# Kernel optimization log

Measured on AMD Instinct MI355X. Metric: run time of the kernel, lower is better.

Reference implementation:

```python
import math
import jax
import jax.numpy as jnp
from jax import lax
import numpy as np

D_MODEL = 1024
BATCH = 2
SEQ = 16384
DEPTH = 4

GRID_W = 64
CTX_LEN = 256
BLK = 128
WINDOW = 128
N_BRANCH = 4
BRANCH_W = D_MODEL // 4
D_FF = 4 * D_MODEL
ROPE_BASE = 10000.0
NEG_INF = -1e30
A_HEADS = 4
A_DQK = BRANCH_W // (2 * A_HEADS)
A_DV = BRANCH_W // A_HEADS
B_HEADS = 4
B_D = BRANCH_W // B_HEADS
B_LORA_W = 64
B_LORA_A = 64
B_LORA_G = 128
B_GN_EPS = 64e-5
C_HEADS = 4
C_DK = BRANCH_W // (2 * C_HEADS)
C_DV = BRANCH_W // C_HEADS
D_QHEADS = 4
D_KVHEADS = 2
D_D = BRANCH_W // D_QHEADS

A_COLS = (A_HEADS * 2 * A_DQK, A_HEADS * 2 * A_DQK, A_HEADS * A_DV)
B_COLS = (BRANCH_W, BRANCH_W, BRANCH_W, B_LORA_W, B_LORA_W, B_LORA_A, B_LORA_A, B_LORA_G)
C_COLS = (C_HEADS * C_DK, C_HEADS * C_DK, C_HEADS * C_DV, BRANCH_W)
D_COLS = (D_QHEADS * D_D, D_KVHEADS * D_D, D_KVHEADS * D_D)
GROUP_COLS = (sum(A_COLS), sum(B_COLS), sum(C_COLS), sum(D_COLS), N_BRANCH * D_MODEL)
W_IN_COLS = sum(GROUP_COLS)


def split_cols(x, sizes):
    return jnp.split(x, np.cumsum(sizes)[:-1].tolist(), axis=-1)


def rms_norm(x, g, eps=1e-6):
    xf = x.astype(jnp.float32)
    y = xf * lax.rsqrt(jnp.mean(xf * xf, axis=-1, keepdims=True) + eps)
    return (y * g.astype(jnp.float32)).astype(x.dtype)


def head_norm(x, g, b=None, eps=1e-5, center=True):
    xf = x.astype(jnp.float32)
    if center:
        xf = xf - jnp.mean(xf, axis=-1, keepdims=True)
    y = xf * lax.rsqrt(jnp.mean(xf * xf, axis=-1, keepdims=True) + eps)
    y = y.reshape(x.shape[:-2] + (-1,)) * g.astype(jnp.float32)
    if b is not None:
        y = y + b.astype(jnp.float32)
    return y.astype(x.dtype)


def rope_angles(pos, dim):
    inv_freq = ROPE_BASE ** (-jnp.arange(dim // 2, dtype=jnp.float32) / (dim // 2))
    return pos[:, None] * inv_freq[None, :]


def axial_rope_angles(rows, head_dim):
    row = jnp.repeat(jnp.arange(rows, dtype=jnp.float32), GRID_W)
    col = jnp.tile(jnp.arange(GRID_W, dtype=jnp.float32), rows)
    return rope_angles(row, head_dim // 2), rope_angles(col, head_dim // 2)


def rotate_half(x):
    x1, x2 = jnp.split(x, 2, axis=-1)
    return jnp.concatenate([-x2, x1], axis=-1)


def apply_rope(x, ang):
    full = jnp.concatenate([ang, ang], axis=-1)
    shp = (ang.shape[0],) + (1,) * (x.ndim - 3) + (full.shape[-1],)
    cos = jnp.cos(full).reshape(shp).astype(x.dtype)
    sin = jnp.sin(full).reshape(shp).astype(x.dtype)
    return x * cos + rotate_half(x) * sin


def apply_axial_rope(x, ang_r, ang_c):
    xr, xc = jnp.split(x, 2, axis=-1)
    return jnp.concatenate([apply_rope(xr, ang_r), apply_rope(xc, ang_c)], axis=-1)


def centred_shift(x):
    z = jnp.zeros_like(x[:, :1])
    prev = jnp.concatenate([z, x[:, :-1]], axis=1)
    nxt = jnp.concatenate([x[:, 1:], z], axis=1)
    return 0.5 * (prev + nxt)


def diff_attention(cols_l, cols_x, p, ang_r, ang_c, layer_idx, ctx_out):
    def heads(cols):
        q, k, v = split_cols(cols, A_COLS)
        sh = cols.shape[:2]
        return (q.reshape(sh + (A_HEADS, 2, A_DQK)), k.reshape(sh + (A_HEADS, 2, A_DQK)),
                v.reshape(sh + (A_HEADS, A_DV)))
    ql, kl, vl = heads(cols_l)
    qx, kx, vx = heads(cols_x)
    ql = apply_axial_rope(ql, ang_r, ang_c)
    kl = apply_axial_rope(kl, ang_r, ang_c)
    lam_init = 0.8 - 0.6 * math.exp(-0.3 * layer_idx)
    lq = p['diff_lam_q'].astype(jnp.float32)
    lk = p['diff_lam_k'].astype(jnp.float32)
    lam = jnp.exp(jnp.sum(lq[0] * lk[0])) - jnp.exp(jnp.sum(lq[1] * lk[1])) + lam_init
    scale = A_DQK ** -0.5

    def attend(q, k, v):
        s = jnp.einsum('bqhcd,bkhcd->bhcqk', q, k).astype(jnp.float32) * scale
        pr = jax.nn.softmax(s, axis=-1)
        wgt = (pr[:, :, 0] - lam * pr[:, :, 1]).astype(v.dtype)
        return jnp.einsum('bhqk,bkhd->bqhd', wgt, v)

    B, S = cols_l.shape[:2]
    nb = S // BLK
    k_all = jnp.concatenate([kx, kl], axis=1)
    v_all = jnp.concatenate([vx, vl], axis=1)
    q_blocks = jnp.swapaxes(ql.reshape(B, nb, BLK, A_HEADS, 2, A_DQK), 0, 1)
    o_blocks = lax.map(lambda qb: attend(qb, k_all, v_all), q_blocks)
    o_l = jnp.swapaxes(o_blocks, 0, 1).reshape(B, S, A_HEADS, A_DV)

    def finish(o):
        return head_norm(o, p['diff_subln'], center=False) * (1.0 - lam_init)
    y_l = finish(o_l)
    y_x = finish(attend(qx, kx, vx)) if ctx_out else None
    return y_l, y_x


def rwkv7_scan(r, w, k, v, kk, b, s0, reverse):
    tm = lambda t: jnp.moveaxis(t.astype(jnp.float32), 1, 0)

    def step(S, inp):
        rt, wt, kt, vt, kkt, bt = inp
        sa = jnp.einsum('bhvk,bhk->bhv', S, -kkt)
        S = S * wt[:, :, None, :] + sa[..., None] * bt[:, :, None, :] + vt[..., None] * kt[:, :, None, :]
        return S, jnp.einsum('bhvk,bhk->bhv', S, rt)

    S, y = lax.scan(step, s0, (tm(r), tm(w), tm(k), tm(v), tm(kk), tm(b)), reverse=reverse)
    return S, jnp.moveaxis(y, 0, 1)


def rwkv7_time_mix(cols_l, cols_x, p, ctx_out):
    hd = lambda t: t.reshape(t.shape[:-1] + (B_HEADS, B_D))

    def prep(cols):
        xs = cols + (centred_shift(cols) - cols) * p['rwkv_mu']
        r, k, v, wl_f, wl_b, al_f, al_b, gl = split_cols(xs, B_COLS)
        kk = hd(k * p['rwkv_kk'])
        kk = kk * lax.rsqrt(jnp.maximum(jnp.sum(kk * kk, axis=-1, keepdims=True), 1e-12))
        dirs = []
        for d, (wl, al) in enumerate(((wl_f, al_f), (wl_b, al_b))):
            w = -jax.nn.softplus(-(p['rwkv_w0'][d] + jnp.tanh(wl) @ p['rwkv_w2'][d])) - 0.5
            a = jax.nn.sigmoid(p['rwkv_a0'][d] + al @ p['rwkv_a2'][d])
            kd = k * (1.0 + (a - 1.0) * p['rwkv_ka'])
            dirs.append((hd(jnp.exp(-jnp.exp(w))), hd(kd), kk * hd(a)))
        return hd(r), hd(v), kk, gl, dirs

    rl, vl, kkl, gll, dirs_l = prep(cols_l)
    rx, vx, kkx, glx, dirs_x = prep(cols_x)
    s0 = jnp.zeros((cols_l.shape[0], B_HEADS, B_D, B_D), jnp.float32)
    outs_l, outs_x = [], []
    for d, rev in enumerate((False, True)):
        dec_x, kd_x, b_x = dirs_x[d]
        dec_l, kd_l, b_l = dirs_l[d]
        s_x, y_x = rwkv7_scan(rx, dec_x, kd_x, vx, kkx, b_x, s0, rev)
        _, y_l = rwkv7_scan(rl, dec_l, kd_l, vl, kkl, b_l, s_x, rev)
        outs_l.append((y_l, kd_l))
        outs_x.append((y_x, kd_x))

    def finish(outs, r, v, gl):
        y = head_norm(outs[0][0] + outs[1][0], p['rwkv_lnx_g'], p['rwkv_lnx_b'], eps=B_GN_EPS).astype(v.dtype)
        bonus = sum(jnp.sum(r * kd * p['rwkv_rk'], axis=-1, keepdims=True) * v for _, kd in outs)
        gate = jax.nn.sigmoid(gl) @ p['rwkv_g2']
        return (y + bonus.reshape(y.shape)) * gate

    y_l = finish(outs_l, rl, vl, gll)
    y_x = finish(outs_x, rx, vx, glx) if ctx_out else None
    return y_l, y_x


def retention_chunkwise(q, k, v, log_g, s0):
    B, T, H, _ = q.shape
    n = T // BLK
    chunks = lambda t: jnp.swapaxes(t.astype(jnp.float32).reshape(B, n, BLK, H, t.shape[-1]), 0, 1)
    idx = jnp.arange(BLK, dtype=jnp.float32)
    rel = idx[:, None] - idx[None, :]
    dmat = jnp.where(rel[None] >= 0, jnp.exp(jnp.maximum(rel, 0.0)[None] * log_g[:, None, None]), 0.0)
    q_dec = jnp.exp((idx[:, None] + 1.0) * log_g[None, :])
    k_dec = jnp.exp((BLK - 1.0 - idx[:, None]) * log_g[None, :])
    c_dec = jnp.exp(BLK * log_g)

    def step(S, blk):
        qc, kc, vc = blk
        sc = jnp.einsum('bihd,bjhd->bhij', qc, kc) * dmat[None]
        o = jnp.einsum('bhij,bjhe->bihe', sc, vc) + jnp.einsum('bihd,bhde->bihe', qc * q_dec[None, :, :, None], S)
        S = S * c_dec[None, :, None, None] + jnp.einsum('bjhd,bjhe->bhde', kc * k_dec[None, :, :, None], vc)
        return S, o

    S, o = lax.scan(step, s0, (chunks(q), chunks(k), chunks(v)))
    return S, jnp.swapaxes(o, 0, 1).reshape(B, T, H, v.shape[-1])


def retention(cols_l, cols_x, p, ang, ctx_out):
    def heads(cols):
        q, k, v, g = split_cols(cols, C_COLS)
        sh = cols.shape[:2]
        return (q.reshape(sh + (C_HEADS, C_DK)), k.reshape(sh + (C_HEADS, C_DK)) * (C_DK ** -0.5),
                v.reshape(sh + (C_HEADS, C_DV)), g)
    ql, kl, vl, gl = heads(cols_l)
    qx, kx, vx, gx = heads(cols_x)
    ql = apply_rope(ql, ang)
    kl = apply_rope(kl, ang)
    log_g = jax.nn.log_sigmoid(p['ret_decay'].astype(jnp.float32))
    s0 = jnp.zeros((cols_l.shape[0], C_HEADS, C_DK, C_DV), jnp.float32)
    flip = lambda t: t[:, ::-1]
    s_xf, o_xf = retention_chunkwise(qx, kx, vx, log_g[0], s0)
    _, o_lf = retention_chunkwise(ql, kl, vl, log_g[0], s_xf)
    s_xb, o_xb = retention_chunkwise(flip(qx), flip(kx), flip(vx), log_g[1], s0)
    _, o_lb = retention_chunkwise(flip(ql), flip(kl), flip(vl), log_g[1], s_xb)

    def finish(o, g):
        return head_norm(o, p['ret_gn']).astype(g.dtype) * jax.nn.silu(g)
    y_l = finish(o_lf + flip(o_lb), gl)
    y_x = finish(o_xf + flip(o_xb), gx) if ctx_out else None
    return y_l, y_x


def window_gqa(cols_l, cols_x, p, ang_r, ang_c, ctx_out):
    G = D_QHEADS // D_KVHEADS

    def heads(cols):
        q, k, v = split_cols(cols, D_COLS)
        sh = cols.shape[:2]
        return (q.reshape(sh + (D_QHEADS, D_D)), k.reshape(sh + (D_KVHEADS, D_D)),
                v.reshape(sh + (D_KVHEADS, D_D)))
    ql, kl, vl = heads(cols_l)
    qx, kx, vx = heads(cols_x)
    ql = apply_axial_rope(ql, ang_r, ang_c)
    kl = apply_axial_rope(kl, ang_r, ang_c)
    scale = D_D ** -0.5
    sink = p['win_sink'].astype(jnp.float32).reshape(D_KVHEADS, G)
    B, S = cols_l.shape[:2]
# ... rest of the reference not shown
```

## Files before the change

kernel.hip:

```cpp
#include <hip/hip_runtime.h>
#include <hip/hip_cooperative_groups.h>
#include <stdint.h>
#include <stdio.h>
namespace cg = cooperative_groups;

typedef unsigned short u16;
typedef __attribute__((ext_vector_type(8))) __bf16 bf8;
typedef __attribute__((ext_vector_type(2))) __bf16 bf2;
typedef __attribute__((ext_vector_type(2))) float f2;
typedef __attribute__((ext_vector_type(4))) float f4;
typedef __attribute__((ext_vector_type(16))) float f16;
typedef __attribute__((ext_vector_type(4))) unsigned u4;
typedef __attribute__((ext_vector_type(2))) unsigned u2;

#ifndef MULTI_LAUNCH
#define MULTI_LAUNCH 0
#endif

constexpr int DM = 1024, NB = 2, SEQ = 16384, CTX = 256, TT = SEQ + CTX, NR = NB * TT, DEPTH = 4;
constexpr int WINC = 7296, DFF = 4096;
constexpr int PACD = 2048, PCB = 1152;
constexpr size_t MiB = 1u << 20;
constexpr size_t OFF_CTXRES = 0, OFF_MOD = 2 * MiB, OFF_CTR = 2 * MiB + 512 * 1024, OFF_TAB = 3 * MiB, OFF_WA = 6 * MiB,
                 OFF_H = 25 * MiB, OFF_ACD = 90 * MiB, OFF_CB = 220 * MiB, OFF_SCAN = 294 * MiB, OFF_GB = 441 * MiB,
                 OFF_DS = 458 * MiB, OFF_SIN = 475 * MiB, OFF_WM = 484 * MiB,
                 OFF_M = OFF_SCAN, OFF_MO = OFF_CB, OFF_U = 90 * MiB, OFF_DN = 360 * MiB;
constexpr size_t ARR = (size_t)NR * 256;
constexpr float LOG2E = 1.4426950408889634f;
constexpr int LDT = 72;
constexpr int EPS = 132;
constexpr int SMEM_BYTES = 2 * 2 * 128 * LDT * 2 + 5376;

struct Params {
  const float *x, *c, *ctx, *c_ctx, *ada_w, *ada_b, *n_pre_mix, *n_post_mix, *n_pre_mlp, *n_post_mlp, *w_in,
      *lam_q, *lam_k, *subln, *mu, *w0, *w2, *a0, *a2, *g2, *rkk, *rka, *rrk, *lnx_g, *lnx_b, *ret_decay, *ret_gn,
      *win_sink, *w_branch, *w_out, *w_up, *w_down;
  float* out;
  unsigned char* ws;
};

__device__ __forceinline__ float bf2f(u16 h) { return __uint_as_float(((unsigned)h) << 16); }
__device__ __forceinline__ unsigned pk2(float a, float b) {
  bf2 r = __builtin_convertvector((f2){a, b}, bf2);
  return __builtin_bit_cast(unsigned, r);
}
__device__ __forceinline__ u16 f2bf(float a) { return (u16)(pk2(a, 0.f) & 0xffffu); }
__device__ __forceinline__ float lo16(unsigned x) { return __uint_as_float(x << 16); }
__device__ __forceinline__ float hi16(unsigned x) { return __uint_as_float(x & 0xffff0000u); }
__device__ __forceinline__ void store8(u16* dst, const float* v) {
  u4 o;
  o[0] = pk2(v[0], v[1]); o[1] = pk2(v[2], v[3]); o[2] = pk2(v[4], v[5]); o[3] = pk2(v[6], v[7]);
  *(u4*)dst = o;
}
__device__ __forceinline__ float wsum(float x) {
  x += __builtin_bit_cast(float, __builtin_amdgcn_update_dpp(0, __builtin_bit_cast(int, x), 0xB1, 0xF, 0xF, true));
  x += __builtin_bit_cast(float, __builtin_amdgcn_update_dpp(0, __builtin_bit_cast(int, x), 0x4E, 0xF, 0xF, true));
  x += __builtin_bit_cast(float, __builtin_amdgcn_update_dpp(0, __builtin_bit_cast(int, x), 0x141, 0xF, 0xF, true));
  x += __builtin_bit_cast(float, __builtin_amdgcn_update_dpp(0, __builtin_bit_cast(int, x), 0x140, 0xF, 0xF, true));
  x += __builtin_bit_cast(float, __builtin_amdgcn_update_dpp(0, __builtin_bit_cast(int, x), 0x142, 0xA, 0xF, false));
  x += __builtin_bit_cast(float, __builtin_amdgcn_update_dpp(0, __builtin_bit_cast(int, x), 0x143, 0xC, 0xF, false));
  return __builtin_bit_cast(float, __builtin_amdgcn_readlane(__builtin_bit_cast(int, x), 63));
}
__device__ __forceinline__ float xhalf_max(float v) {
  auto r = __builtin_amdgcn_permlane32_swap(__float_as_uint(v), __float_as_uint(v), false, false);
  return fmaxf(__uint_as_float(r[0]), __uint_as_float(r[1]));
}
__device__ __forceinline__ float xhalf_sum(float v) {
  auto r = __builtin_amdgcn_permlane32_swap(__float_as_uint(v), __float_as_uint(v), false, false);
  return __uint_as_float(r[0]) + __uint_as_float(r[1]);
}
__device__ __forceinline__ int ltid() { int t = threadIdx.x; asm volatile("" : "+v"(t)); return t; }
__device__ __forceinline__ float fexp2(float x) { return __builtin_amdgcn_exp2f(x); }
__device__ __forceinline__ float fsigmoid(float x) { return __builtin_amdgcn_rcpf(1.f + fexp2(-x * LOG2E)); }
__device__ __forceinline__ int swz23(int r) { return (r & 0x13) | ((r & 4) << 1) | ((r & 8) >> 1); }

__device__ __forceinline__ float* xrow(const Params& p, int row) {
  int b = row >= TT ? 1 : 0;
  int t = row - b * TT;
  if (t < CTX) return (float*)(p.ws + OFF_CTXRES) + (size_t)(b * CTX + t) * DM;
  return p.out + (size_t)(b * SEQ + t - CTX) * DM;
}
__device__ __forceinline__ const float* modrow(const Params& p, int layer, int row) {
  int b = row >= TT ? 1 : 0;
  int t = row - b * TT;
  int which = t < CTX ? 2 : b;
  return (const float*)(p.ws + OFF_MOD) + (size_t)(layer * 3 + which) * 6 * DM;
}

__device__ __forceinline__ bool gemm_tile_of(int k, int ntn, int& mt, int& nt) {
  const int x = blockIdx.x & 7, lb = blockIdx.x >> 3, nlb = gridDim.x >> 3;
  const int mstart = x * 32 + (x < 4 ? x : 4), mcount = 32 + (x < 4 ? 1 : 0);
  const int j = lb + k * nlb;
  if (j >= mcount * ntn) return false;
  int mg, rm, jj;
  if (j < 32 * ntn) { mg = j / (8 * ntn); rm = 8; jj = j - mg * 8 * ntn; }
  else { mg = 4; rm = 1; jj = j - 32 * ntn; }
  nt = jj / rm;
  mt = mstart + mg * 8 + (jj - nt * rm);
  return true;
}

template <int NI>
struct GemmPipe { u4 ra0[4], rb0[2 * NI], ra1[4], rb1[2 * NI]; };

template <int NI>
__device__ __forceinline__ void gemm_prefetch(GemmPipe<NI>& pp, const u16* __restrict__ A, int lda,
                                              const u16* __restrict__ B, int ldb) {
  const int tid = ltid();
  const int crow = tid >> 3, ckc = (tid & 7) * 8;
  const u16* Ap = A + (size_t)crow * lda + ckc;
  const u16* Bp = B + (size_t)crow * ldb + ckc;
  const size_t astep = (size_t)32 * lda, bstep = (size_t)32 * ldb;
#pragma unroll
  for (int i = 0; i < 4; i++) { pp.ra0[i] = *(const u4*)(Ap + i * astep); pp.ra1[i] = *(const u4*)(Ap + i * astep + 64); }
#pragma unroll
  for (int i = 0; i < 2 * NI; i++) { pp.rb0[i] = *(const u4*)(Bp + i * bstep); pp.rb1[i] = *(const u4*)(Bp + i * bstep + 64); }
}

template <int NI>
__device__ __forceinline__ void gemm_main(f16 (&acc)[2][NI], GemmPipe<NI>& pp, const u16* __restrict__ A, int lda,
                                          const u16* __restrict__ B, int ldb, int K, u16* sm) {
  const int tid = ltid(), lane = tid & 63, wid = tid >> 6, wm = wid >> 1, wn = wid & 1;
  const int r = lane & 31, hh = lane >> 5;
  u16* sa = sm;
  u16* sb = sm + 2 * 128 * LDT;
  const int nk = K >> 6;
  const int crow = tid >> 3, ckc = (tid & 7) * 8;
  const u16* Ap = A + (size_t)crow * lda + ckc;
  const u16* Bp = B + (size_t)crow * ldb + ckc;
  const size_t astep = (size_t)32 * lda, bstep = (size_t)32 * ldb;
  auto gload = [&](u4 (&ra)[4], u4 (&rb)[2 * NI], int kt) {
#pragma unroll
    for (int i = 0; i < 4; i++) ra[i] = *(const u4*)(Ap + i * astep + kt * 64);
#pragma unroll
    for (int i = 0; i < 2 * NI; i++) rb[i] = *(const u4*)(Bp + i * bstep + kt * 64);
  };
  auto swrite = [&](const u4 (&ra)[4], const u4 (&rb)[2 * NI], int buf) {
    const int nb = buf * 128 * LDT;
#pragma unroll
    for (int i = 0; i < 4; i++) *(u4*)(sa + nb + (crow + 32 * i) * LDT + ckc) = ra[i];
#pragma unroll
    for (int i = 0; i < 2 * NI; i++) *(u4*)(sb + nb + (crow + 32 * i) * LDT + ckc) = rb[i];
  };
  auto compute = [&](int buf) {
    const u16* a0 = sa + buf * 128 * LDT + (64 * wm + r) * LDT + 8 * hh;
    const u16* b0 = sb + buf * 128 * LDT + (32 * NI * wn + r) * LDT + 8 * hh;
#pragma unroll
    for (int s = 0; s < 4; s++) {
      bf8 af[2], bfr[NI];
#pragma unroll
      for (int mi = 0; mi < 2; mi++) af[mi] = *(const bf8*)(a0 + mi * 32 * LDT + 16 * s);
#pragma unroll
      for (int ni = 0; ni < NI; ni++) bfr[ni] = *(const bf8*)(b0 + ni * 32 * LDT + 16 * s);
#pragma unroll
      for (int mi = 0; mi < 2; mi++)
#pragma unroll
        for (int ni = 0; ni < NI; ni++)
          acc[mi][ni] = __builtin_amdgcn_mfma_f32_32x32x16_bf16(af[mi], bfr[ni], acc[mi][ni], 0, 0, 0);
    }
  };
  swrite(pp.ra0, pp.rb0, 0);
  __syncthreads();
  for (int kt = 0; kt < nk; kt += 2) {
    if (kt + 2 < nk) gload(pp.ra0, pp.rb0, kt + 2);
    compute(0);
    swrite(pp.ra1, pp.rb1, 1);
    __syncthreads();
    if (kt + 3 < nk) gload(pp.ra1, pp.rb1, kt + 3);
    compute(1);
    if (kt + 2 < nk) swrite(pp.ra0, pp.rb0, 0);
    __syncthreads();
  }
}

template <int NI, class F>
__device__ __forceinline__ void gemm_epi(f16 (&acc)[2][NI], float* ep, F&& f) {
  const int tid = ltid(), lane = tid & 63, wid = tid >> 6, wm = wid >> 1, wn = wid & 1;
  const int r = lane & 31, hh = lane >> 5;
#pragma unroll
  for (int mi = 0; mi < 2; mi++)
#pragma unroll
    for (int ni = 0; ni < NI; ni++)
#pragma unroll
      for (int i = 0; i < 16; i++) {
        int row = 64 * wm + 32 * mi + (i & 3) + 8 * (i >> 2) + 4 * hh;
        int col = 32 * NI * wn + 32 * ni + r;
        ep[row * EPS + col] = acc[mi][ni][i];
      }
  __syncthreads();
  constexpr int CG = 8 * NI;
  for (int u = tid; u < 128 * CG; u += 256) {
    int row = u / CG, c8 = (u % CG) * 8;
    f(row, c8, ep + row * EPS + c8);
  }
  __syncthreads();
}

template <int NI>
__device__ __forceinline__ void zero_acc(f16 (&acc)[2][NI]) {
#pragma unroll
  for (int mi = 0; mi < 2; mi++)
#pragma unroll
    for (int ni = 0; ni < NI; ni++)
#pragma unroll
      for (int i = 0; i < 16; i++) acc[mi][ni][i] = 0.f;
}

__device__ __forceinline__ void wconv_tile(const float* __restrict__ src, u16* __restrict__ dst, int K, int N, int idx, float* tl) {
  const int tid = ltid();
  const int ntn = N >> 6;
  const int kt = idx / ntn, nt = idx - kt * ntn;
  const int k0 = kt * 64, n0 = nt * 64;
  const int a = tid >> 6, bb = tid & 63;
  float wv[16];
#pragma unroll
  for (int i = 0; i < 16; i++) wv[i] = src[(size_t)(k0 + i * 4 + a) * N + n0 + bb];
#pragma unroll
  for (int i = 0; i < 16; i++) tl[(i * 4 + a) * 65 + bb] = wv[i];
  __syncthreads();
#pragma unroll 4
  for (int i = 0; i < 16; i++) {
    int n = i * 4 + a;
    dst[(size_t)(n0 + n) * K + k0 + bb] = f2bf(tl[bb * 65 + n]);
  }
  __syncthreads();
}

__device__ __forceinline__ void wconv_layer(const Params& p, int l, unsigned char* smem) {
  float* tl = (float*)smem;
  u16* winT = (u16*)(p.ws + OFF_WA);
  u16* wbrT = winT + (size_t)WINC * DM;
  u16* woutT = wbrT + (size_t)4 * DM * 256;
  u16* wupT = (u16*)(p.ws + OFF_WM);
  u16* wdnT = wupT + (size_t)DFF * DM;
  const int n0 = 1824, n1 = n0 + 256, n2 = n1 + 256, n3 = n2 + 1024, n4 = n3 + 1024;
  for (int it = blockIdx.x; it < n4; it += gridDim.x) {
    if (it < n0) wconv_tile(p.w_in + (size_t)l * DM * WINC, winT, DM, WINC, it, tl);
    else if (it < n1) {
      int j = it - n0, n = j >> 6;
      wconv_tile(p.w_branch + ((size_t)l * 4 + n) * 256 * DM, wbrT + (size_t)n * DM * 256, 256, DM, j & 63, tl);
    } else if (it < n2) wconv_tile(p.w_out + (size_t)l * DM * DM, woutT, DM, DM, it - n1, tl);
    else if (it < n3) wconv_tile(p.w_up + (size_t)l * DM * DFF, wupT, DM, DFF, it - n2, tl);
    else wconv_tile(p.w_down + (size_t)l * DFF * DM, wdnT, DFF, DM, it - n3, tl);
  }
}

__device__ __forceinline__ void phase_pro(const Params& p, unsigned char* smem) {
  const int tid = ltid(), lane = tid & 63, wid = tid >> 6;
  float* sil = (float*)smem;
  float* red = sil + 3 * DM;
  float* modv = (float*)(p.ws + OFF_MOD);
  for (int it = blockIdx.x; it < DEPTH * 96; it += gridDim.x) {
    int l = it / 96, cgp = it - l * 96;
    for (int i = tid; i < 3 * DM; i += 256) {
      int w = i >> 10, k = i & 1023;
      float v = w < 2 ? p.c[w * DM + k] : p.c_ctx[k];
      sil[i] = v * fsigmoid(v);
    }
    __syncthreads();
    const float* W = p.ada_w + (size_t)l * DM * 6 * DM + cgp * 64 + lane;
    float a0 = 0.f, a1 = 0.f, a2 = 0.f;
#pragma unroll 16
    for (int k = wid * 256; k < wid * 256 + 256; k++) {
      float w = W[(size_t)k * 6 * DM];
      a0 += sil[k] * w; a1 += sil[DM + k] * w; a2 += sil[2 * DM + k] * w;
    }
    red[(wid * 3 + 0) * 64 + lane] = a0; red[(wid * 3 + 1) * 64 + lane] = a1; red[(wid * 3 + 2) * 64 + lane] = a2;
    __syncthreads();
    if (tid < 192) {
      int w = tid >> 6;
      float s = red[(0 * 3 + w) * 64 + lane] + red[(1 * 3 + w) * 64 + lane] + red[(2 * 3 + w) * 64 + lane] + red[(3 * 3 + w) * 64 + lane];
      int col = cgp * 64 + lane;
      modv[(size_t)(l * 3 + w) * 6 * DM + col] = s + p.ada_b[(size_t)l * 6 * DM + col];
    }
    __syncthreads();
  }
  const size_t gtid = (size_t)blockIdx.x * 256 + tid, gsz = (size_t)gridDim.x * 256;
  {
    const f4* src = (const f4*)p.x; f4* dst = (f4*)p.out;
    for (size_t i = gtid; i < (size_t)NB * SEQ * DM / 4; i += gsz) dst[i] = src[i];
    const f4* s2 = (const f4*)p.ctx; f4* d2 = (f4*)(p.ws + OFF_CTXRES);
    for (size_t i = gtid; i < (size_t)NB * CTX * DM / 4; i += gsz) d2[i] = s2[i];
  }
  {
    f2* tabC = (f2*)(p.ws + OFF_TAB);
    f2* tabAr = tabC + 16384 * 16; f2* tabAc = tabAr + 256 * 8; f2* tabDr = tabAc + 64 * 8; f2* tabDc = tabDr + 256 * 16;
    const int total = 16384 * 16 + 256 * 8 + 64 * 8 + 256 * 16 + 64 * 16;
    for (size_t i = gtid; i < (size_t)total; i += gsz) {
      int e = (int)i; int pos, j, nf; f2* dst;
      if (e < 16384 * 16) { pos = e >> 4; j = e & 15; nf = 16; dst = tabC + e; }
      else if ((e -= 16384 * 16) < 256 * 8) { pos = e >> 3; j = e & 7; nf = 8; dst = tabAr + e; }
      else if ((e -= 256 * 8) < 64 * 8) { pos = e >> 3; j = e & 7; nf = 8; dst = tabAc + e; }
      else if ((e -= 64 * 8) < 256 * 16) { pos = e >> 4; j = e & 15; nf = 16; dst = tabDr + e; }
      else { e -= 256 * 16; pos = e >> 4; j = e & 15; nf = 16; dst = tabDc + e; }
      double base = nf == 8 ? 0.31622776601683794 : 0.5623413251903491;
      double f = 1.0;
      for (int q = 0; q < j; q++) f *= base;
      float inv = (float)f;
      float ang = (float)pos * inv;
      double rev = (double)ang * 0.15915494309189535;
      rev -= floor(rev);
      float rv = (float)rev;
      f2 cs; cs.x = __builtin_amdgcn_cosf(rv); cs.y = __builtin_amdgcn_sinf(rv);
      *dst = cs;
    }
  }
  wconv_layer(p, 0, smem);
}

__device__ __forceinline__ void phase_rows(const Params& p, int l, int mode) {
  const int tid = ltid(), lane = tid & 63, wid = __builtin_amdgcn_readfirstlane(tid >> 6);
  u16* H = (u16*)(p.ws + OFF_H);
  const u16* src = (const u16*)(p.ws + (mode == 1 ? OFF_MO : OFF_DN));
  for (int row = blockIdx.x * 4 + wid; row < NR; row += gridDim.x * 4) {
    float* xr = xrow(p, row);
    f4 xv[4];
#pragma unroll
    for (int i = 0; i < 4; i++) xv[i] = *(const f4*)(xr + lane * 4 + 256 * i);
    if (mode != 0) {
      const float* md = modrow(p, l, row);
      const float* gt = md + (mode == 1 ? 2 : 5) * DM;
      const float* gpost = (mode == 1 ? p.n_post_mix : p.n_post_mlp) + (size_t)l * DM;
      float mv[4][4]; float ss = 0.f;
// ... 1042 lines not shown
  auto tile_body = [&](int kt, u4 (&rkL)[2], u4 (&rvL)[2], u4 (&rkW)[2], u4 (&rvW)[2]) {
    if (kt + 2 < ntile) gload(rkL, rvL, kt + 2);
    const u16* Kb = sm + (kt & 1) * 2 * 64 * LDT;
    const u16* Vb = Kb + 64 * LDT;
    const bool first = kt == 0;
#pragma unroll
    for (int pl = 0; pl < 2; pl++) {
      u4 pb[2][2];
      f16 st[2];
#pragma unroll
      for (int kb = 0; kb < 2; kb++) {
#pragma unroll
        for (int i = 0; i < 16; i++) st[kb][i] = 0.f;
#pragma unroll
        for (int s = 0; s < 2; s++) {
          bf8 a = *(const bf8*)(Kb + (32 * kb + swz23(r)) * LDT + 32 * pl + 16 * s + 8 * hh);
          st[kb] = __builtin_amdgcn_mfma_f32_32x32x16_bf16(a, qf[pl][s], st[kb], 0, 0, 0);
        }
      }
      float mt = st[0][0];
#pragma unroll
      for (int i = 1; i < 16; i++) mt = fmaxf(mt, st[0][i]);
#pragma unroll
      for (int i = 0; i < 16; i++) mt = fmaxf(mt, st[1][i]);
      mt = xhalf_max(mt);
      if (first || __any(mt > m[pl] + 8.f)) {
        const float mn = first ? mt : fmaxf(m[pl], mt);
        const float al = first ? 1.f : fexp2(m[pl] - mn);
        m[pl] = mn; lsum[pl] *= al;
#pragma unroll
        for (int i = 0; i < 16; i++) { O[pl][0][i] *= al; O[pl][1][i] *= al; }
      }
      const float mm = m[pl];
      float ls = 0.f;
#pragma unroll
      for (int kb = 0; kb < 2; kb++) {
#pragma unroll
        for (int i = 0; i < 16; i++) { float e = fexp2(st[kb][i] - mm); st[kb][i] = e; ls += e; }
#pragma unroll
        for (int s = 0; s < 2; s++)
#pragma unroll
          for (int q = 0; q < 4; q++) pb[kb][s][q] = pk2(st[kb][8 * s + 2 * q], st[kb][8 * s + 2 * q + 1]);
      }
      lsum[pl] += ls;
#pragma unroll
      for (int dt = 0; dt < 2; dt++)
#pragma unroll
        for (int kb = 0; kb < 2; kb++)
#pragma unroll
          for (int s = 0; s < 2; s++) {
            bf8 a = *(const bf8*)(Vb + (32 * dt + r) * LDT + 32 * kb + 16 * s + 8 * hh);
            O[pl][dt] = __builtin_amdgcn_mfma_f32_32x32x16_bf16(a, __builtin_bit_cast(bf8, pb[kb][s]), O[pl][dt], 0, 0, 0);
          }
      __builtin_amdgcn_sched_barrier(0);
    }
    if (kt + 1 < ntile) swrite(rkW, rvW, (kt + 1) & 1);
    __syncthreads();
  };
  for (int kt = 0; kt < ntile; kt += 2) {
    tile_body(kt, rkA, rvA, rkB, rvB);
    tile_body(kt + 1, rkB, rvB, rkA, rvA);
  }
  const float lam_init = 0.8f - 0.6f * __expf(-0.3f * (float)l);
  float d0 = 0.f, d1 = 0.f;
  for (int i = 0; i < 32; i++) {
    d0 += p.lam_q[(l * 2 + 0) * 32 + i] * p.lam_k[(l * 2 + 0) * 32 + i];
    d1 += p.lam_q[(l * 2 + 1) * 32 + i] * p.lam_k[(l * 2 + 1) * 32 + i];
  }
  const float lam = __expf(d0) - __expf(d1) + lam_init;
  const float i0 = 1.f / xhalf_sum(lsum[0]);
  const float i1 = lam / xhalf_sum(lsum[1]);
  float ss = 0.f;
#pragma unroll
  for (int dt = 0; dt < 2; dt++)
#pragma unroll
    for (int i = 0; i < 16; i++) { float o = O[0][dt][i] * i0 - O[1][dt][i] * i1; O[0][dt][i] = o; ss += o * o; }
  ss = xhalf_sum(ss);
  const float rs = rsqrtf(ss * (1.f / 64.f) + 1e-5f) * (1.f - lam_init);
  const float* gs = p.subln + l * 256 + hd * 64;
#pragma unroll
  for (int dt = 0; dt < 2; dt++)
#pragma unroll
    for (int i4 = 0; i4 < 4; i4++) {
      const int dv = 32 * dt + 8 * i4 + 4 * hh;
      u2 ov;
      ov[0] = pk2(O[0][dt][4 * i4 + 0] * rs * gs[dv + 0], O[0][dt][4 * i4 + 1] * rs * gs[dv + 1]);
      ov[1] = pk2(O[0][dt][4 * i4 + 2] * rs * gs[dv + 2], O[0][dt][4 * i4 + 3] * rs * gs[dv + 3]);
      *(u2*)(ACD + qrow * PACD + hd * 64 + dv) = ov;
    }
}

__device__ __forceinline__ void phase_m1(const Params& p, int l, unsigned char* smem) {
  const int NP = NR / 16, NC = 260 * 4;
  for (int it = blockIdx.x; it < NP + NC; it += gridDim.x) {
    if (it < NP) prepb_tile(p, l, it, (float*)smem);
    else retc1_item(p, l, it - NP, (float*)smem);
  }
}
__device__ __forceinline__ unsigned xb_xcc_id();
__device__ __forceinline__ void phase_m2(const Params& p, int l, unsigned char* smem) {
  __shared__ int s_item;
  unsigned* ctr = (unsigned*)(p.ws + OFF_CTR) + 16 * l;
  const int N0 = 4160, N1 = N0 + 1040, N2 = N1 + 128;
  for (;;) {
    if (threadIdx.x == 0) s_item = (int)atomicAdd(ctr, 1u);
    __syncthreads();
    const int it = s_item;
    __syncthreads();
    if (it >= N2) break;
    if (it < N0) rwkv_s1_item(p, it, (u16*)smem);
    else if (it < N1) attn_item<1>(p, l, it - N0, (u16*)smem);
    else retc2_item(p, l, it - N1);
  }
}
__device__ __forceinline__ void phase_m2b(const Params& p, int l, unsigned char* smem) {
  __shared__ int s_item2;
  unsigned* ctr = (unsigned*)(p.ws + OFF_CTR) + 16 * l;
  for (;;) {
    if (threadIdx.x == 0) s_item2 = (int)atomicAdd(ctr + 1, 1u);
    __syncthreads();
    const int it = s_item2;
    __syncthreads();
    if (it >= 8) break;
    rwkv_s2_item(p, it);
  }
  const int x0 = (int)(xb_xcc_id() & 7u);
  for (int dx = 0; dx < 8; dx++) {
    const int x = (x0 + dx) & 7;
    for (;;) {
      if (threadIdx.x == 0) s_item2 = (int)atomicAdd(ctr + 2 + x, 1u);
      __syncthreads();
      const int j = s_item2;
      __syncthreads();
      if (j >= 130) break;
      attnA2_item(p, l, j < 128 ? x * 128 + j : 1024 + x * 2 + (j - 128), (u16*)smem);
    }
  }
}
__device__ __forceinline__ void phase_m3(const Params& p, int l, unsigned char* smem) {
  const int NF = 2080, NC = 260 * 4;
  for (int it = blockIdx.x; it < NF + NC; it += gridDim.x) {
    if (it < NF) rwkv_s3_item(p, l, it, (u16*)smem);
    else retc3_item(p, l, it - NF, (u16*)smem);
  }
}

__device__ __forceinline__ void phase_merge(const Params& p, int l, unsigned char* smem) {
  const u16* H = (const u16*)(p.ws + OFF_H);
  const u16* winT = (const u16*)(p.ws + OFF_WA);
  const u16* wbrT = winT + (size_t)WINC * DM;
  const u16* ACD = (const u16*)(p.ws + OFF_ACD);
  const u16* GB = (const u16*)(p.ws + OFF_GB);
  u16* M = (u16*)(p.ws + OFF_M);
  GemmPipe<1> pp;
  auto yptr = [&](int n, const u16*& yp, int& yl) {
    if (n == 0) { yp = ACD; yl = PACD; } else if (n == 1) { yp = GB; yl = 256; }
    else if (n == 2) { yp = ACD + 1280; yl = PACD; } else { yp = ACD + 1536; yl = PACD; }
  };
  int mt, nt;
  bool have = gemm_tile_of(0, 16, mt, nt);
  if (have) gemm_prefetch<1>(pp, H + (size_t)mt * 128 * DM, DM, winT + ((size_t)3200 + nt * 64) * DM, DM);
  for (int kk = 0; have; kk++) {
    const int m0 = mt * 128, n0 = nt * 64;
    have = gemm_tile_of(kk + 1, 16, mt, nt);
    f16 macc[2][1];
    zero_acc<1>(macc);
#pragma unroll 1
    for (int n = 0; n < 4; n++) {
      const u16* yp; int yl;
      yptr(n, yp, yl);
      f16 gacc[2][1];
      zero_acc<1>(gacc);
      gemm_main<1>(gacc, pp, H + (size_t)m0 * DM, DM, winT + ((size_t)3200 + n * DM + n0) * DM, DM, DM, (u16*)smem);
      gemm_prefetch<1>(pp, yp + (size_t)m0 * yl, yl, wbrT + ((size_t)n * DM + n0) * 256, 256);
      unsigned sg[2][8];
#pragma unroll
      for (int mi = 0; mi < 2; mi++)
#pragma unroll
        for (int i = 0; i < 8; i++) sg[mi][i] = pk2(fsigmoid(gacc[mi][0][2 * i]), fsigmoid(gacc[mi][0][2 * i + 1]));
      f16 yacc[2][1];
      zero_acc<1>(yacc);
      gemm_main<1>(yacc, pp, yp + (size_t)m0 * yl, yl, wbrT + ((size_t)n * DM + n0) * 256, 256, 256, (u16*)smem);
      {
        int m0n = m0, n0n = n0, nn = n + 1;
        bool hv = true;
        if (nn == 4) { hv = have; m0n = mt * 128; n0n = nt * 64; nn = 0; }
        if (hv) gemm_prefetch<1>(pp, H + (size_t)m0n * DM, DM, winT + ((size_t)3200 + nn * DM + n0n) * DM, DM);
      }
#pragma unroll
      for (int mi = 0; mi < 2; mi++)
#pragma unroll
        for (int i = 0; i < 8; i++) {
          macc[mi][0][2 * i] += lo16(sg[mi][i]) * yacc[mi][0][2 * i];
          macc[mi][0][2 * i + 1] += hi16(sg[mi][i]) * yacc[mi][0][2 * i + 1];
        }
    }
    gemm_epi<1>(macc, (float*)smem, [&](int row, int c8, const float* e) {
      store8(M + (size_t)(m0 + row) * DM + n0 + c8, e);
    });
  }
}

template <int ACT>
__device__ __forceinline__ void phase_gemm(const u16* A, const u16* WT, u16* OUT, int N, int K, unsigned char* smem) {
  const int ntn = N >> 7;
  GemmPipe<2> pp;
  int mt, nt;
  bool have = gemm_tile_of(0, ntn, mt, nt);
  if (have) gemm_prefetch<2>(pp, A + (size_t)mt * 128 * K, K, WT + (size_t)nt * 128 * K, K);
  for (int kk = 0; have; kk++) {
    const int m0 = mt * 128, n0 = nt * 128;
    f16 acc[2][2];
    zero_acc<2>(acc);
    gemm_main<2>(acc, pp, A + (size_t)m0 * K, K, WT + (size_t)n0 * K, K, K, (u16*)smem);
    have = gemm_tile_of(kk + 1, ntn, mt, nt);
    if (have) gemm_prefetch<2>(pp, A + (size_t)mt * 128 * K, K, WT + (size_t)nt * 128 * K, K);
    gemm_epi<2>(acc, (float*)smem, [&](int row, int c8, const float* e) {
      float v[8];
#pragma unroll
      for (int i = 0; i < 8; i++) { float x = e[i]; if (ACT == 1) { x = fmaxf(x, 0.f); x = x * x; } v[i] = x; }
      store8(OUT + (size_t)(m0 + row) * N + n0 + c8, v);
    });
  }
}

__device__ __forceinline__ unsigned xb_xcc_id() { return (unsigned)__builtin_amdgcn_s_getreg((3 << 11) | 20) & 0xFu; }

constexpr int PH_PER_LAYER = 11;
constexpr int NPHASE = 2 + DEPTH * PH_PER_LAYER;

__device__ __forceinline__ void run_phase(const Params& p, int ph, unsigned char* smem) {
  if (ph == 0) { phase_pro(p, smem); return; }
  if (ph == 1) { phase_rows(p, 0, 0); return; }
  const int l = (ph - 2) / PH_PER_LAYER, s = (ph - 2) % PH_PER_LAYER;
  unsigned char* ws = p.ws;
  switch (s) {
    case 0: phase_gemm1(p, l, smem); break;
    case 1: phase_m1(p, l, smem); break;
    case 2: phase_m2(p, l, smem); break;
    case 3: phase_m2b(p, l, smem); break;
    case 4: phase_m3(p, l, smem); break;
    case 5: phase_merge(p, l, smem); break;
    case 6: phase_gemm<0>((const u16*)(ws + OFF_M), (const u16*)(ws + OFF_WA) + (size_t)WINC * DM + (size_t)4 * DM * 256,
                          (u16*)(ws + OFF_MO), DM, DM, smem); break;
    case 7: phase_rows(p, l, 1); break;
    case 8: phase_gemm<1>((const u16*)(ws + OFF_H), (const u16*)(ws + OFF_WM), (u16*)(ws + OFF_U), DFF, DM, smem); break;
    case 9: phase_gemm<0>((const u16*)(ws + OFF_U), (const u16*)(ws + OFF_WM) + (size_t)DFF * DM, (u16*)(ws + OFF_DN), DM, DFF, smem); break;
    case 10: phase_rows(p, l, 2); if (l + 1 < DEPTH) wconv_layer(p, l + 1, smem); break;
  }
}

__global__ void __launch_bounds__(256, 2) mega_kernel(Params p) {
  __shared__ __attribute__((aligned(16))) unsigned char smem[SMEM_BYTES];
  cg::grid_group grid = cg::this_grid();
  for (int ph = 0; ph < NPHASE; ph++) {
    run_phase(p, ph, smem);
    if (ph + 1 < NPHASE) {
      grid.sync();
    }
  }
}

#if MULTI_LAUNCH
__global__ void __launch_bounds__(256, 2) phase_kernel(Params p, int ph) {
  __shared__ __attribute__((aligned(16))) unsigned char smem[SMEM_BYTES];
  run_phase(p, ph, smem);
}
#endif

extern "C" void kernel_launch(void* const* d_in, const int* in_sizes, int n_in, void* d_out, int out_size, void* d_ws,
                              size_t ws_size, hipStream_t stream) {
  Params p{};
  const float** pp = (const float**)&p;
  for (int i = 0; i < 32; i++) pp[i] = (const float*)d_in[i];
  p.out = (float*)d_out;
  p.ws = (unsigned char*)d_ws;
#if MULTI_LAUNCH
  hipMemsetAsync((unsigned char*)d_ws + OFF_CTR, 0, 256, stream);
  for (int ph = 0; ph < NPHASE; ph++) phase_kernel<<<dim3(512), dim3(256), 0, stream>>>(p, ph);
#else
  static int grid_blocks = 0;
  if (!grid_blocks) {
    int dev = 0, cus = 0, per_cu = 0;
    hipGetDevice(&dev);
    hipDeviceGetAttribute(&cus, hipDeviceAttributeMultiprocessorCount, dev);
    hipOccupancyMaxActiveBlocksPerMultiprocessor(&per_cu, mega_kernel, 256, 0);
    if (per_cu > 2) per_cu = 2;
    if (per_cu < 1) per_cu = 1;
    grid_blocks = cus * per_cu;
  }
  (void)hipMemsetAsync((unsigned char*)d_ws + OFF_CTR, 0, 4096, stream);
  void* args[] = {&p};
  hipError_t e = hipLaunchCooperativeKernel((void*)mega_kernel, dim3(grid_blocks), dim3(256), args, 0, stream);
  if (e != hipSuccess) fprintf(stderr, "cooperative launch failed: %s (grid %d)\n", hipGetErrorString(e), grid_blocks);
#endif
}
```

Baseline: 18.51 ms.

## Widen merge-phase GEMM tiles to 128 columns with single-stage pipeline and packed accumulator

The gated branch-merge phase now uses 128x128 output tiles instead of 128x64, halving the number of tiles and the re-reads of the H activation rows per output column. To fit the larger accumulators in registers, it adds a new GEMM main loop with one register prefetch stage instead of two, and keeps the running merge sum packed as bf16 pairs rather than fp32. This trades register pressure and some latency hiding for more data reuse per tile. Storing the partial sum in bf16 across four branches adds rounding error.

```diff
diff --git a/kernel.hip b/kernel.hip
--- a/kernel.hip
+++ b/kernel.hip
@@ -169,6 +169,66 @@
     if (kt + 3 < nk) gload(pp.ra1, pp.rb1, kt + 3);
     compute(1);
     if (kt + 2 < nk) swrite(pp.ra0, pp.rb0, 0);
+    __syncthreads();
+  }
+}
+
+template <int NI>
+struct GemmPipe1 { u4 ra[4], rb[2 * NI]; };
+template <int NI>
+__device__ __forceinline__ void gemm_prefetch1(GemmPipe1<NI>& pp, const u16* __restrict__ A, int lda,
+                                               const u16* __restrict__ B, int ldb) {
+  const int tid = ltid();
+  const int crow = tid >> 3, ckc = (tid & 7) * 8;
+#pragma unroll
+  for (int i = 0; i < 4; i++) pp.ra[i] = *(const u4*)(A + (size_t)(crow + 32 * i) * lda + ckc);
+#pragma unroll
+  for (int i = 0; i < 2 * NI; i++) pp.rb[i] = *(const u4*)(B + (size_t)(crow + 32 * i) * ldb + ckc);
+}
+template <int NI>
+__device__ __forceinline__ void gemm_main1(f16 (&acc)[2][NI], GemmPipe1<NI>& pp, const u16* __restrict__ A, int lda,
+                                           const u16* __restrict__ B, int ldb, int K, u16* sm) {
+  const int tid = ltid(), lane = tid & 63, wid = tid >> 6, wm = wid >> 1, wn = wid & 1;
+  const int r = lane & 31, hh = lane >> 5;
+  u16* sa = sm;
+  u16* sb = sm + 2 * 128 * LDT;
+  const int nk = K >> 6;
+  const int crow = tid >> 3, ckc = (tid & 7) * 8;
+  const u16* Ap = A + (size_t)crow * lda + ckc;
+  const u16* Bp = B + (size_t)crow * ldb + ckc;
+  const size_t astep = (size_t)32 * lda, bstep = (size_t)32 * ldb;
+  auto swrite = [&](int buf) {
+    const int nb = buf * 128 * LDT;
+#pragma unroll
+    for (int i = 0; i < 4; i++) *(u4*)(sa + nb + (crow + 32 * i) * LDT + ckc) = pp.ra[i];
+#pragma unroll
+    for (int i = 0; i < 2 * NI; i++) *(u4*)(sb + nb + (crow + 32 * i) * LDT + ckc) = pp.rb[i];
+  };
+  swrite(0);
+  __syncthreads();
+  for (int kt = 0; kt < nk; kt++) {
+    if (kt + 1 < nk) {
+#pragma unroll
+      for (int i = 0; i < 4; i++) pp.ra[i] = *(const u4*)(Ap + i * astep + (kt + 1) * 64);
+#pragma unroll
+      for (int i = 0; i < 2 * NI; i++) pp.rb[i] = *(const u4*)(Bp + i * bstep + (kt + 1) * 64);
+    }
+    const u16* a0 = sa + (kt & 1) * 128 * LDT + (64 * wm + r) * LDT + 8 * hh;
+    const u16* b0 = sb + (kt & 1) * 128 * LDT + (32 * NI * wn + r) * LDT + 8 * hh;
+#pragma unroll
+    for (int s = 0; s < 4; s++) {
+      bf8 af[2], bfr[NI];
+#pragma unroll
+      for (int mi = 0; mi < 2; mi++) af[mi] = *(const bf8*)(a0 + mi * 32 * LDT + 16 * s);
+#pragma unroll
+      for (int ni = 0; ni < NI; ni++) bfr[ni] = *(const bf8*)(b0 + ni * 32 * LDT + 16 * s);
+#pragma unroll
+      for (int mi = 0; mi < 2; mi++)
+#pragma unroll
+        for (int ni = 0; ni < NI; ni++)
+          acc[mi][ni] = __builtin_amdgcn_mfma_f32_32x32x16_bf16(af[mi], bfr[ni], acc[mi][ni], 0, 0, 0);
+    }
+    if (kt + 1 < nk) swrite((kt + 1) & 1);
     __syncthreads();
   }
 }
@@ -1517,50 +1577,69 @@
   const u16* ACD = (const u16*)(p.ws + OFF_ACD);
   const u16* GB = (const u16*)(p.ws + OFF_GB);
   u16* M = (u16*)(p.ws + OFF_M);
-  GemmPipe<1> pp;
+  GemmPipe1<2> pp;
   auto yptr = [&](int n, const u16*& yp, int& yl) {
     if (n == 0) { yp = ACD; yl = PACD; } else if (n == 1) { yp = GB; yl = 256; }
     else if (n == 2) { yp = ACD + 1280; yl = PACD; } else { yp = ACD + 1536; yl = PACD; }
   };
   int mt, nt;
-  bool have = gemm_tile_of(0, 16, mt, nt);
-  if (have) gemm_prefetch<1>(pp, H + (size_t)mt * 128 * DM, DM, winT + ((size_t)3200 + nt * 64) * DM, DM);
+  bool have = gemm_tile_of(0, 8, mt, nt);
+  if (have) gemm_prefetch1<2>(pp, H + (size_t)mt * 128 * DM, DM, winT + ((size_t)3200 + nt * 128) * DM, DM);
   for (int kk = 0; have; kk++) {
-    const int m0 = mt * 128, n0 = nt * 64;
-    have = gemm_tile_of(kk + 1, 16, mt, nt);
-    f16 macc[2][1];
-    zero_acc<1>(macc);
+    const int m0 = mt * 128, n0 = nt * 128;
+    have = gemm_tile_of(kk + 1, 8, mt, nt);
+    unsigned mpk[2][2][8];
+#pragma unroll
+    for (int mi = 0; mi < 2; mi++)
+#pragma unroll
+      for (int ni = 0; ni < 2; ni++)
+#pragma unroll
+        for (int i = 0; i < 8; i++) mpk[mi][ni][i] = 0u;
 #pragma unroll 1
     for (int n = 0; n < 4; n++) {
       const u16* yp; int yl;
       yptr(n, yp, yl);
-      f16 gacc[2][1];
-      zero_acc<1>(gacc);
-      gemm_main<1>(gacc, pp, H + (size_t)m0 * DM, DM, winT + ((size_t)3200 + n * DM + n0) * DM, DM, DM, (u16*)smem);
-      gemm_prefetch<1>(pp, yp + (size_t)m0 * yl, yl, wbrT + ((size_t)n * DM + n0) * 256, 256);
-      unsigned sg[2][8];
-#pragma unroll
-      for (int mi = 0; mi < 2; mi++)
-#pragma unroll
-        for (int i = 0; i < 8; i++) sg[mi][i] = pk2(fsigmoid(gacc[mi][0][2 * i]), fsigmoid(gacc[mi][0][2 * i + 1]));
-      f16 yacc[2][1];
-      zero_acc<1>(yacc);
-      gemm_main<1>(yacc, pp, yp + (size_t)m0 * yl, yl, wbrT + ((size_t)n * DM + n0) * 256, 256, 256, (u16*)smem);
+      unsigned sg[2][2][8];
+      {
+        f16 gacc[2][2];
+        zero_acc<2>(gacc);
+        gemm_main1<2>(gacc, pp, H + (size_t)m0 * DM, DM, winT + ((size_t)3200 + n * DM + n0) * DM, DM, DM, (u16*)smem);
+        gemm_prefetch1<2>(pp, yp + (size_t)m0 * yl, yl, wbrT + ((size_t)n * DM + n0) * 256, 256);
+#pragma unroll
+        for (int mi = 0; mi < 2; mi++)
+#pragma unroll
+          for (int ni = 0; ni < 2; ni++)
+#pragma unroll
+            for (int i = 0; i < 8; i++) sg[mi][ni][i] = pk2(fsigmoid(gacc[mi][ni][2 * i]), fsigmoid(gacc[mi][ni][2 * i + 1]));
+      }
+      f16 yacc[2][2];
+      zero_acc<2>(yacc);
+      gemm_main1<2>(yacc, pp, yp + (size_t)m0 * yl, yl, wbrT + ((size_t)n * DM + n0) * 256, 256, 256, (u16*)smem);
       {
         int m0n = m0, n0n = n0, nn = n + 1;
         bool hv = true;
-        if (nn == 4) { hv = have; m0n = mt * 128; n0n = nt * 64; nn = 0; }
-        if (hv) gemm_prefetch<1>(pp, H + (size_t)m0n * DM, DM, winT + ((size_t)3200 + nn * DM + n0n) * DM, DM);
+        if (nn == 4) { hv = have; m0n = mt * 128; n0n = nt * 128; nn = 0; }
+        if (hv) gemm_prefetch1<2>(pp, H + (size_t)m0n * DM, DM, winT + ((size_t)3200 + nn * DM + n0n) * DM, DM);
       }
 #pragma unroll
       for (int mi = 0; mi < 2; mi++)
 #pragma unroll
-        for (int i = 0; i < 8; i++) {
-          macc[mi][0][2 * i] += lo16(sg[mi][i]) * yacc[mi][0][2 * i];
-          macc[mi][0][2 * i + 1] += hi16(sg[mi][i]) * yacc[mi][0][2 * i + 1];
-        }
-    }
-    gemm_epi<1>(macc, (float*)smem, [&](int row, int c8, const float* e) {
+        for (int ni = 0; ni < 2; ni++)
+#pragma unroll
+          for (int i = 0; i < 8; i++) {
+            const float a = lo16(mpk[mi][ni][i]) + lo16(sg[mi][ni][i]) * yacc[mi][ni][2 * i];
+            const float c2 = hi16(mpk[mi][ni][i]) + hi16(sg[mi][ni][i]) * yacc[mi][ni][2 * i + 1];
+            mpk[mi][ni][i] = pk2(a, c2);
+          }
+    }
+    f16 macc[2][2];
+#pragma unroll
+    for (int mi = 0; mi < 2; mi++)
+#pragma unroll
+      for (int ni = 0; ni < 2; ni++)
+#pragma unroll
+        for (int i = 0; i < 8; i++) { macc[mi][ni][2 * i] = lo16(mpk[mi][ni][i]); macc[mi][ni][2 * i + 1] = hi16(mpk[mi][ni][i]); }
+    gemm_epi<2>(macc, (float*)smem, [&](int row, int c8, const float* e) {
       store8(M + (size_t)(m0 + row) * DM + n0 + c8, e);
     });
   }
```

After: 18.32 ms. No clear change (-1.0%).
